# Kernel tuning notes

Measured on AMD Instinct MI355X. Metric: run time of the kernel, lower is better.

The kernel has to match this reference:

```python
import math
import jax
import jax.numpy as jnp
from jax import lax

D_MODEL = 1024
BATCH = 16
SEQ = 256
DEPTH = 2
DEC_BATCH = 4
DEC_SEQ = 4096
PAST_LEN = 256

GRID_W = 64
HEAD_DIM = 64
N_DIR = 2
ATT_WIDTH = 3 * D_MODEL // 8
ATT_HEADS = ATT_WIDTH // HEAD_DIM
ATT_KV_HEADS = 2
ATT_GROUP = ATT_HEADS // ATT_KV_HEADS
KV_WIDTH = ATT_KV_HEADS * HEAD_DIM
WINDOW = 128
ATT_BLOCK = 128
ATT_SCALE = HEAD_DIM ** -0.5
ROPE_BASE = 10000.0
SSD_WIDTH = 3 * D_MODEL // 8
SSD_HEADS = SSD_WIDTH // HEAD_DIM
SSD_STATE = 64
SSD_GROUPS = 2
SSD_CONV = 5
SSD_CHUNK = 128
SSD_CONV_CH = SSD_WIDTH + 2 * SSD_GROUPS * SSD_STATE
RWKV_WIDTH = D_MODEL // 4
RWKV_HEADS = RWKV_WIDTH // HEAD_DIM
RWKV_W_RANK = 64
RWKV_A_RANK = 64
RWKV_G_RANK = 128
RWKV_COLS = 3 * RWKV_WIDTH + RWKV_W_RANK + RWKV_A_RANK + RWKV_G_RANK
RWKV_GN_EPS = 64e-5
RWKV_SPLITS = (RWKV_WIDTH, 2 * RWKV_WIDTH, 3 * RWKV_WIDTH, 3 * RWKV_WIDTH + RWKV_W_RANK, 3 * RWKV_WIDTH + RWKV_W_RANK + RWKV_A_RANK)
IN_SIZES = (ATT_WIDTH, KV_WIDTH, KV_WIDTH, SSD_WIDTH, SSD_CONV_CH, N_DIR * SSD_HEADS, RWKV_COLS)
IN_COLS = sum(IN_SIZES)
IN_SPLITS = tuple(sum(IN_SIZES[:i + 1]) for i in range(len(IN_SIZES) - 1))
FFN_HIDDEN = -(-8 * D_MODEL // (3 * 256)) * 256
DEEPNORM_ALPHA = (2 * DEPTH) ** 0.25
DEEPNORM_BETA = (8 * DEPTH) ** -0.25
LN_EPS = 1e-5


def layer_norm(x, w, b):
    xf = x.astype(jnp.float32)
    mu = jnp.mean(xf, -1, keepdims=True)
    var = jnp.mean(jnp.square(xf - mu), -1, keepdims=True)
    return ((xf - mu) * lax.rsqrt(var + LN_EPS)).astype(x.dtype) * w + b


def adaln_modulation(cond, w_mod, b_mod):
    return (jax.nn.silu(cond) @ w_mod + b_mod)[:, None, :]


def two_way(t):
    return jnp.stack([t, t[:, ::-1]])


def orient(t):
    return jnp.stack([t[0], t[1][:, ::-1]])


def axial_rope(x):
    T = x.shape[1]
    rows = T // GRID_W
    row = jnp.repeat(jnp.arange(rows), GRID_W).astype(jnp.float32)
    col = jnp.tile(jnp.arange(GRID_W), rows).astype(jnp.float32)
    half = HEAD_DIM // 2
    inv_freq = 1.0 / (ROPE_BASE ** (jnp.arange(0, half, 2, dtype=jnp.float32) / half))

    def rotate(xa, pos):
        ang = pos[:, None] * inv_freq[None, :]
        cos = jnp.cos(ang)[None, :, None, :].astype(x.dtype)
        sin = jnp.sin(ang)[None, :, None, :].astype(x.dtype)
        x1, x2 = xa[..., : half // 2], xa[..., half // 2:]
        return jnp.concatenate([x1 * cos - x2 * sin, x2 * cos + x1 * sin], axis=-1)

    return jnp.concatenate([rotate(x[..., :half], row), rotate(x[..., half:], col)], axis=-1)


def context_attention(q, k, v, sink):
    B, S = q.shape[:2]
    nb = S // ATT_BLOCK
    qb = jnp.moveaxis(q.reshape(B, nb, ATT_BLOCK, ATT_KV_HEADS, ATT_GROUP, HEAD_DIM), 1, 0)
    sink_f = sink.astype(jnp.float32).reshape(1, ATT_KV_HEADS, ATT_GROUP, 1)
    vf = v.astype(jnp.float32)

    def one_block(qblk):
        s = jnp.einsum('bqhgd,bkhd->bhgqk', qblk, k, preferred_element_type=jnp.float32) * ATT_SCALE
        m = jnp.maximum(jnp.max(s, -1), sink_f)
        p = jnp.exp(s - m[..., None])
        den = jnp.sum(p, -1) + jnp.exp(sink_f - m)
        o = jnp.einsum('bhgqk,bkhd->bhgqd', p, vf) / den[..., None]
        return o.transpose(0, 3, 1, 2, 4)

    o = lax.map(one_block, qb)
    return jnp.moveaxis(o, 0, 1).reshape(B, S, ATT_WIDTH).astype(q.dtype)


def latent_attention(q, k, v, k_ctx, v_ctx, sink):
    B, T = q.shape[:2]
    nb = T // ATT_BLOCK
    qb = q.reshape(B, nb, ATT_BLOCK, ATT_KV_HEADS, ATT_GROUP, HEAD_DIM)

    def band(t):
        tp = jnp.pad(t, ((0, 0), (ATT_BLOCK, ATT_BLOCK), (0, 0), (0, 0)))
        tp = tp.reshape(B, nb + 2, ATT_BLOCK, ATT_KV_HEADS, HEAD_DIM)
        return jnp.concatenate([tp[:, :-2], tp[:, 1:-1], tp[:, 2:]], axis=2)

    kb, vb = band(k), band(v)
    blk = jnp.arange(nb)[:, None] * ATT_BLOCK
    q_pos = blk + jnp.arange(ATT_BLOCK)[None, :]
    k_pos = blk - ATT_BLOCK + jnp.arange(3 * ATT_BLOCK)[None, :]
    kp = k_pos[:, None, :]
    valid = (jnp.abs(q_pos[:, :, None] - kp) <= WINDOW) & (kp >= 0) & (kp < T)
    s_loc = jnp.einsum('bnqhgd,bnkhd->bnhgqk', qb, kb, preferred_element_type=jnp.float32) * ATT_SCALE
    s_loc = jnp.where(valid[None, :, None, None], s_loc, -jnp.inf)
    s_ctx = jnp.einsum('bnqhgd,bkhd->bnhgqk', qb, k_ctx, preferred_element_type=jnp.float32) * ATT_SCALE
    sink_f = sink.astype(jnp.float32).reshape(1, 1, ATT_KV_HEADS, ATT_GROUP, 1)
    m = jnp.maximum(jnp.maximum(jnp.max(s_loc, -1), jnp.max(s_ctx, -1)), sink_f)
    p_loc = jnp.exp(s_loc - m[..., None])
    p_ctx = jnp.exp(s_ctx - m[..., None])
    den = jnp.sum(p_loc, -1) + jnp.sum(p_ctx, -1) + jnp.exp(sink_f - m)
    o = (jnp.einsum('bnhgqk,bnkhd->bnhgqd', p_loc, vb.astype(jnp.float32))
         + jnp.einsum('bnhgqk,bkhd->bnhgqd', p_ctx, v_ctx.astype(jnp.float32))) / den[..., None]
    return o.transpose(0, 1, 4, 2, 3, 5).reshape(B, T, ATT_WIDTH).astype(q.dtype)


def centred_depthwise_conv(x, w, b):
    y = lax.conv_general_dilated(x, w[:, None, :].astype(x.dtype), window_strides=(1,),
                                 padding=[(SSD_CONV // 2, SSD_CONV // 2)],
                                 dimension_numbers=('NWC', 'WIO', 'NWC'),
                                 feature_group_count=x.shape[-1])
    return y + b


def segsum(a):
    L = a.shape[-1]
    cs = jnp.cumsum(a, axis=-1)
    diff = cs[..., :, None] - cs[..., None, :]
    return jnp.where(jnp.tril(jnp.ones((L, L), dtype=bool)), diff, -jnp.inf)


def ssd_chunked_scan(x, a, b, c, state0):
    B, T, H, P = x.shape
    nc = T // SSD_CHUNK
    x = x.reshape(B, nc, SSD_CHUNK, H, P)
    b = b.reshape(B, nc, SSD_CHUNK, H, -1)
    c = c.reshape(B, nc, SSD_CHUNK, H, -1)
    a = a.reshape(B, nc, SSD_CHUNK, H).transpose(0, 3, 1, 2)
    a_cum = jnp.cumsum(a, axis=-1)
    decay_in = jnp.exp(segsum(a))
    cb = jnp.einsum('bclhn,bcshn->bhcls', c, b)
    y_diag = jnp.einsum('bhcls,bcshp->bclhp', cb * decay_in, x)
    decay_to_end = jnp.exp(a_cum[..., -1:] - a_cum)
    chunk_states = jnp.einsum('bclhn,bhcl,bclhp->bchpn', b, decay_to_end, x)
    states = jnp.concatenate([state0[:, None], chunk_states], axis=1)
    chunk_decay = jnp.exp(segsum(jnp.pad(a_cum[..., -1], ((0, 0), (0, 0), (1, 0)))))
    states = jnp.einsum('bhzc,bchpn->bzhpn', chunk_decay, states)
    y_off = jnp.einsum('bclhn,bchpn,bhcl->bclhp', c, states[:, :-1], jnp.exp(a_cum))
    return (y_diag + y_off).reshape(B, T, H, P), states[:, -1]


def ssd_mixer(z, xbc, dt_raw, lp, state0):
    B, T, _ = z.shape
    f32 = jnp.float32
    xbc = jax.nn.silu(centred_depthwise_conv(xbc, lp['ssd_conv_w'], lp['ssd_conv_b'])).astype(f32)
    xs, bm, cm = jnp.split(xbc, [SSD_WIDTH, SSD_WIDTH + SSD_GROUPS * SSD_STATE], axis=-1)
    rep = SSD_HEADS // SSD_GROUPS
    xs = xs.reshape(B, T, SSD_HEADS, HEAD_DIM)
    bm = jnp.repeat(bm.reshape(B, T, SSD_GROUPS, SSD_STATE), rep, axis=2)
    cm = jnp.repeat(cm.reshape(B, T, SSD_GROUPS, SSD_STATE), rep, axis=2)
    dt = jnp.moveaxis(dt_raw.reshape(B, T, N_DIR, SSD_HEADS), 2, 0).astype(f32)
    dt = orient(jax.nn.softplus(dt + lp['ssd_dt_bias'][:, None, None, :].astype(f32)))
    a = -jnp.exp(lp['ssd_a_log'].astype(f32))
    x_s = two_way(xs) * dt[..., None]
    a_s = dt * a[:, None, None, :]
    y_s, fin = jax.vmap(ssd_chunked_scan)(x_s, a_s, two_way(bm), two_way(cm), state0.astype(f32))
    y = y_s[0] + y_s[1][:, ::-1] + lp['ssd_d'][:, None].astype(f32) * xs
    y = y.reshape(B, T, SSD_WIDTH) * jax.nn.silu(z.astype(f32))
    y = y * lax.rsqrt(jnp.mean(jnp.square(y), -1, keepdims=True) + LN_EPS) * lp['ssd_norm_w']
    return y.astype(z.dtype), fin


def bidir_token_shift(p):
    prev = jnp.pad(p, ((0, 0), (1, 0), (0, 0)))[:, :-1]
    nxt = jnp.pad(p, ((0, 0), (0, 1), (0, 0)))[:, 1:]
    return 0.5 * (prev + nxt)


def rwkv_mixer(p, lp, state0):
    B, T, _ = p.shape
    f32 = jnp.float32
    pf = p.astype(f32)
    pf = pf + lp['rwkv_mu'] * (bidir_token_shift(pf) - pf)
    r, k, v, wd, ad, gd = jnp.split(pf, RWKV_SPLITS, axis=-1)
    w_raw = lp['rwkv_w0'][:, None, None, :] + jnp.einsum('btr,drc->dbtc', jnp.tanh(wd), lp['rwkv_w_up'])
    decay = jnp.exp(-jnp.exp(-jax.nn.softplus(-w_raw) - 0.5))
    a = jax.nn.sigmoid(lp['rwkv_a0'][:, None, None, :] + jnp.einsum('btr,drc->dbtc', ad, lp['rwkv_a_up']))
    g = jax.nn.sigmoid(gd) @ lp['rwkv_g_up']

    def heads(t):
        return t.reshape(t.shape[:-1] + (RWKV_HEADS, HEAD_DIM))

    kk = heads(k * lp['rwkv_k_k'])
    kk = kk * lax.rsqrt(jnp.sum(kk * kk, -1, keepdims=True) + 1e-12)
    k_d = heads(k[None] * (1.0 + (a - 1.0) * lp['rwkv_k_a']))
    r_h, v_h = heads(r), heads(v)
    seq = (two_way(r_h), orient(heads(decay)), orient(k_d), two_way(v_h), two_way(kk), orient(heads(a)))
    seq = tuple(jnp.moveaxis(t, 2, 0) for t in seq)

    def step(S, inp):
        r_t, w_t, k_t, v_t, kk_t, a_t = inp
        sk = jnp.einsum('dbhvk,dbhk->dbhv', S, kk_t)
        S = (S * w_t[..., None, :] - sk[..., :, None] * (kk_t * a_t)[..., None, :]
             + v_t[..., :, None] * k_t[..., None, :])
        return S, jnp.einsum('dbhvk,dbhk->dbhv', S, r_t)

    fin, o = lax.scan(step, state0.astype(f32), seq)
    o = jnp.moveaxis(o, 0, 2)
    o = o[0] + o[1][:, ::-1]
    mu = jnp.mean(o, -1, keepdims=True)
# ... rest of the reference not shown
```

## Files before the change

### kernel.hip

```cpp
#include <hip/hip_runtime.h>
#include <hip/hip_cooperative_groups.h>
#include <stdint.h>
#include <stdio.h>
namespace cg = cooperative_groups;

#ifndef MEGA
#define MEGA 1
#endif

#define DI __device__ __forceinline__
typedef __attribute__((ext_vector_type(8))) short bf16x8;
typedef __attribute__((ext_vector_type(4))) float f32x4;
typedef unsigned short bf16_t;

constexpr int NTOK = 20480, NCTX = 4096;
constexpr int PROJ_LD = 2704, LR_LD = 1280, OUTS_LD = 1280, HID_LD = 2816;
constexpr size_t OFF_K = 20971520, OFF_V = 22020096, OFF_SSD = 23068672, OFF_RWKV = 24641536;
constexpr int TS = 16;
constexpr int RW0 = 1680;
constexpr int SMEM_BYTES = 73728;

DI float bf2f(bf16_t h) { return __uint_as_float(((unsigned)h) << 16); }
DI bf16_t f2bf(float f) { unsigned u = __float_as_uint(f); u += 0x7fffu + ((u >> 16) & 1u); return (bf16_t)(u >> 16); }
DI float sigmoidf_(float x) { return 1.f / (1.f + __expf(-x)); }
// ... 186 lines not shown
        ushort4 o;
        o.x = f2bf(v[i].x * (1.f + sc[i].x) + sh[i].x); o.y = f2bf(v[i].y * (1.f + sc[i].y) + sh[i].y);
        o.z = f2bf(v[i].z * (1.f + sc[i].z) + sh[i].z); o.w = f2bf(v[i].w * (1.f + sc[i].w) + sh[i].w);
        ((ushort4*)(p.hA + (size_t)tok * 1024))[lane + 64 * i] = o;
      }
    }
  }
}

template <class Epi>
DI void gemm_phase(const bf16_t* __restrict__ A0, int lda0, const bf16_t* __restrict__ A1, int lda1, int ksplit,
                   const bf16_t* __restrict__ B, int Mt, int Nt, int K, Epi epi, int bid, int nb, char* smem) {
  bf16_t* As = (bf16_t*)smem;
  bf16_t* Bs = As + 2 * 128 * 32;
  const int tid = my_tid(), lane = tid & 63, wv = tid >> 6, wm = wv >> 1, wn = wv & 1, r = lane & 15, q = lane >> 4;
  const int lrow = tid >> 2, lk = (tid & 3) * 8;
  const int lsw = (((tid & 3) ^ ((lrow >> 2) & 3)) * 8);
  const int fsw = ((q ^ ((r >> 2) & 3)) * 8);
  const int nk = K / 32;
  const int xcd = bid & 7, jb = bid >> 3, nbx = nb >> 3, mpx = Mt >> 3;
  const int ntx = mpx * Nt;
  for (int idx = jb; idx < ntx; idx += nbx) {
    const int g = idx / (4 * Nt), rem = idx - g * 4 * Nt;
    const int nt = rem >> 2, mt = xcd * mpx + g * 4 + (rem & 3);
    f32x4 acc[4][4];
#pragma unroll
    for (int i = 0; i < 4; ++i)
#pragma unroll
      for (int j = 0; j < 4; ++j) acc[i][j] = (f32x4){0.f, 0.f, 0.f, 0.f};
    uint4 a00, a01, b00, b01, a10, a11, b10, b11;
#define GLOAD(kt_, x0, x1, y0, y1) { int k0 = (kt_) * 32; const bf16_t* Ap = A0; int lda = lda0; int kk = k0; \
      if (k0 >= ksplit) { Ap = A1; lda = lda1; kk = k0 - ksplit; } \
      x0 = *(const uint4*)(Ap + (size_t)(mt * 128 + lrow) * lda + kk + lk); \
      x1 = *(const uint4*)(Ap + (size_t)(mt * 128 + lrow + 64) * lda + kk + lk); \
      y0 = *(const uint4*)(B + (size_t)(nt * 128 + lrow) * K + k0 + lk); \
      y1 = *(const uint4*)(B + (size_t)(nt * 128 + lrow + 64) * K + k0 + lk); }
#define LSTORE(buf_, x0, x1, y0, y1) { bf16_t* an = As + (buf_) * 128 * 32; bf16_t* bn = Bs + (buf_) * 128 * 32; \
      *(uint4*)(an + lrow * 32 + lsw) = x0; *(uint4*)(an + (lrow + 64) * 32 + lsw) = x1; \
      *(uint4*)(bn + lrow * 32 + lsw) = y0; *(uint4*)(bn + (lrow + 64) * 32 + lsw) = y1; }
    auto compute = [&](int buf) {
      const bf16_t* as = As + buf * 128 * 32;
      const bf16_t* bs = Bs + buf * 128 * 32;
      bf16x8 af[4], bfr[4];
#pragma unroll
      for (int i = 0; i < 4; ++i) af[i] = *(const bf16x8*)(as + (wm * 64 + i * 16 + r) * 32 + fsw);
#pragma unroll
      for (int j = 0; j < 4; ++j) bfr[j] = *(const bf16x8*)(bs + (wn * 64 + j * 16 + r) * 32 + fsw);
#pragma unroll
      for (int i = 0; i < 4; ++i)
#pragma unroll
        for (int j = 0; j < 4; ++j) acc[i][j] = __builtin_amdgcn_mfma_f32_16x16x32_bf16(af[i], bfr[j], acc[i][j], 0, 0, 0);
    };
    GLOAD(0, a00, a01, b00, b01);
    GLOAD(1, a10, a11, b10, b11);
    LSTORE(0, a00, a01, b00, b01);
    __syncthreads();
    for (int kt = 0; kt < nk; kt += 2) {
      if (kt + 2 < nk) GLOAD(kt + 2, a00, a01, b00, b01);
      compute(0);
      LSTORE(1, a10, a11, b10, b11);
      __syncthreads();
      if (kt + 3 < nk) GLOAD(kt + 3, a10, a11, b10, b11);
      compute(1);
      if (kt + 2 < nk) LSTORE(0, a00, a01, b00, b01);
      __syncthreads();
    }
    epi(acc, mt * 128 + wm * 64, nt * 128 + wn * 64, r, q);
  }
}

#define RAW_BARRIER() do { asm volatile("s_waitcnt lgkmcnt(0)" ::: "memory"); __builtin_amdgcn_s_barrier(); asm volatile("" ::: "memory"); } while (0)
template <class Epi>
DI void gemm_phase_dma(const bf16_t* __restrict__ A0, int lda0, const bf16_t* __restrict__ A1, int lda1, int ksplit,
                       const bf16_t* __restrict__ B, int Mt, int Nt, int K, Epi epi, int bid, int nb, char* smem) {
  bf16_t* Ls = (bf16_t*)smem;
  const int tid = my_tid(), lane = tid & 63, wv = tid >> 6, wm = wv >> 1, wn = wv & 1, r = lane & 15, q = lane >> 4;
  const int fsw = ((q ^ ((r >> 2) & 3)) * 8);
  const int lr_ = lane >> 2, ls_ = lane & 3;
  const int csrc = (ls_ ^ ((lr_ >> 2) & 3)) * 8;
  const int nk = K / 32;
  const int xcd = bid & 7, jb = bid >> 3, nbx = nb >> 3, mpx = Mt >> 3;
  const int ntx = mpx * Nt;
  const int wrow = __builtin_amdgcn_readfirstlane(wv) * 32;
  int mt = 0, nt = 0; size_t arow = 0; const bf16_t* bsrc = B;
  auto set_tile = [&](int idx_) {
    const int g = idx_ / (4 * Nt), rem = idx_ - g * 4 * Nt;
    nt = rem >> 2; mt = xcd * mpx + g * 4 + (rem & 3);
    arow = (size_t)(mt * 128 + wrow + lr_);
    bsrc = B + (size_t)(nt * 128 + wrow + lr_) * K + csrc;
  };
  int idx = jb;
  if (idx < ntx) set_tile(idx);
  bool primed = false;
  while (idx < ntx) {
    const int cmt = mt, cnt = nt;
    f32x4 acc[4][4];
#pragma unroll
    for (int i = 0; i < 4; ++i)
#pragma unroll
      for (int j = 0; j < 4; ++j) acc[i][j] = (f32x4){0.f, 0.f, 0.f, 0.f};
    auto glds = [&](int kt, int st) {
      const int k0 = kt * 32;
      const bf16_t* Ap = A0; int lda = lda0; int kk = k0;
      if (k0 >= ksplit) { Ap = A1; lda = lda1; kk = k0 - ksplit; }
      const bf16_t* asrc = Ap + arow * lda + kk + csrc;
      bf16_t* la = Ls + st * 8192 + wrow * 32;
      __builtin_amdgcn_global_load_lds((const unsigned*)asrc, (__attribute__((address_space(3))) unsigned*)la, 16, 0, 0);
      __builtin_amdgcn_global_load_lds((const unsigned*)(asrc + (size_t)16 * lda), (__attribute__((address_space(3))) unsigned*)(la + 16 * 32), 16, 0, 0);
      bf16_t* lb = la + 4096;
      __builtin_amdgcn_global_load_lds((const unsigned*)(bsrc + k0), (__attribute__((address_space(3))) unsigned*)lb, 16, 0, 0);
      __builtin_amdgcn_global_load_lds((const unsigned*)(bsrc + (size_t)16 * K + k0), (__attribute__((address_space(3))) unsigned*)(lb + 16 * 32), 16, 0, 0);
    };
    const unsigned aaddr0 = (unsigned)(size_t)smem + (unsigned)(((wm * 64 + r) * 32 + fsw) * 2);
    const unsigned baddr0 = (unsigned)(size_t)smem + 8192u + (unsigned)(((wn * 64 + r) * 32 + fsw) * 2);
    auto compute = [&](int st) {
      bf16x8 af0, af1, af2, af3, bf0, bf1, bf2, bf3;
      const unsigned aa = aaddr0 + (unsigned)st * 16384u, ba = baddr0 + (unsigned)st * 16384u;
      asm volatile("ds_read_b128 %0, %8\n\tds_read_b128 %1, %8 offset:1024\n\tds_read_b128 %2, %8 offset:2048\n\tds_read_b128 %3, %8 offset:3072\n\t"
                   "ds_read_b128 %4, %9\n\tds_read_b128 %5, %9 offset:1024\n\tds_read_b128 %6, %9 offset:2048\n\tds_read_b128 %7, %9 offset:3072\n\t"
                   "s_waitcnt lgkmcnt(0)"
                   : "=&v"(af0), "=&v"(af1), "=&v"(af2), "=&v"(af3), "=&v"(bf0), "=&v"(bf1), "=&v"(bf2), "=&v"(bf3)
                   : "v"(aa), "v"(ba) : "memory");
#define MF(i_, a_) acc[i_][0] = __builtin_amdgcn_mfma_f32_16x16x32_bf16(a_, bf0, acc[i_][0], 0, 0, 0); \
                   acc[i_][1] = __builtin_amdgcn_mfma_f32_16x16x32_bf16(a_, bf1, acc[i_][1], 0, 0, 0); \
                   acc[i_][2] = __builtin_amdgcn_mfma_f32_16x16x32_bf16(a_, bf2, acc[i_][2], 0, 0, 0); \
                   acc[i_][3] = __builtin_amdgcn_mfma_f32_16x16x32_bf16(a_, bf3, acc[i_][3], 0, 0, 0);
      MF(0, af0) MF(1, af1) MF(2, af2) MF(3, af3)
#undef MF
    };
    if (!primed) { asm volatile("s_waitcnt vmcnt(0)" ::: "memory"); glds(0, 0); glds(1, 1); primed = true; }
    else asm volatile("s_waitcnt vmcnt(0)" ::: "memory");
    int st = 0, st2 = 2;
    for (int kt = 0; kt < nk; ++kt) {
      if (kt + 1 < nk) asm volatile("s_waitcnt vmcnt(4)" ::: "memory");
      else asm volatile("s_waitcnt vmcnt(0)" ::: "memory");
      RAW_BARRIER();
      if (kt + 2 < nk) glds(kt + 2, st2);
      compute(st);
      st = (st == 2) ? 0 : st + 1;
      st2 = (st2 == 2) ? 0 : st2 + 1;
    }
    RAW_BARRIER();
    const int nidx = idx + nbx;
    if (nidx < ntx) { set_tile(nidx); glds(0, 0); glds(1, 1); }
    epi(acc, cmt * 128 + wm * 64, cnt * 128 + wn * 64, r, q);
    idx = nidx;
  }
}

template <class Epi>
DI void gemm_phase_dma256(const bf16_t* __restrict__ A, int lda, const bf16_t* __restrict__ B, int Mt, int Nt, int K, Epi epi, int bid, int nb, char* smem) {
  bf16_t* Ls = (bf16_t*)smem;
  const int tid = my_tid(), lane = tid & 63, wv = tid >> 6, wm = wv >> 1, wn = wv & 1, r = lane & 15, q = lane >> 4;
  const int fsw = ((q ^ ((r >> 2) & 3)) * 8);
  const int lr_ = lane >> 2, ls_ = lane & 3;
  const int csrc = (ls_ ^ ((lr_ >> 2) & 3)) * 8;
  const int nk = K / 32;
  const int xcd = bid & 7, jb = bid >> 3, nbx = nb >> 3, mpx = Mt >> 3;
  const int ntx = mpx * Nt;
  const int wvu = __builtin_amdgcn_readfirstlane(wv);
  const unsigned aaddr0 = (unsigned)(size_t)smem + (unsigned)(((wm * 128 + r) * 32 + fsw) * 2);
  const unsigned baddr0 = (unsigned)(size_t)smem + 16384u + (unsigned)(((wn * 64 + r) * 32 + fsw) * 2);
  int mt = 0, nt = 0; const bf16_t* asrc = A; const bf16_t* bsrc = B;
  auto set_tile = [&](int idx_) {
    const int g = idx_ / (2 * Nt), rem = idx_ - g * 2 * Nt;
    nt = rem >> 1; mt = xcd * mpx + g * 2 + (rem & 1);
    asrc = A + (size_t)(mt * 256 + wvu * 64 + lr_) * lda + csrc;
    bsrc = B + (size_t)(nt * 128 + wvu * 32 + lr_) * K + csrc;
  };
  int idx = jb;
  if (idx < ntx) set_tile(idx);
  bool primed = false;
  while (idx < ntx) {
    const int cmt = mt, cnt = nt;
    f32x4 accA[4][4], accB[4][4];
#pragma unroll
    for (int i = 0; i < 4; ++i)
#pragma unroll
      for (int j = 0; j < 4; ++j) { accA[i][j] = (f32x4){0.f, 0.f, 0.f, 0.f}; accB[i][j] = (f32x4){0.f, 0.f, 0.f, 0.f}; }
    auto glds = [&](int kt, int st) {
      const int k0 = kt * 32;
      bf16_t* la = Ls + st * 12288 + wvu * 64 * 32;
#pragma unroll
      for (int u = 0; u < 4; ++u)
        __builtin_amdgcn_global_load_lds((const unsigned*)(asrc + (size_t)(u * 16) * lda + k0), (__attribute__((address_space(3))) unsigned*)(la + u * 16 * 32), 16, 0, 0);
      bf16_t* lb = Ls + st * 12288 + 8192 + wvu * 32 * 32;
#pragma unroll
      for (int u = 0; u < 2; ++u)
        __builtin_amdgcn_global_load_lds((const unsigned*)(bsrc + (size_t)(u * 16) * K + k0), (__attribute__((address_space(3))) unsigned*)(lb + u * 16 * 32), 16, 0, 0);
    };
    auto compute = [&](int st) {
      bf16x8 af0, af1, af2, af3, bf0, bf1, bf2, bf3;
      const unsigned aa = aaddr0 + (unsigned)st * 24576u, ba = baddr0 + (unsigned)st * 24576u;
      asm volatile("ds_read_b128 %0, %8\n\tds_read_b128 %1, %8 offset:1024\n\tds_read_b128 %2, %8 offset:2048\n\tds_read_b128 %3, %8 offset:3072\n\t"
                   "ds_read_b128 %4, %9\n\tds_read_b128 %5, %9 offset:1024\n\tds_read_b128 %6, %9 offset:2048\n\tds_read_b128 %7, %9 offset:3072\n\t"
                   "s_waitcnt lgkmcnt(0)"
                   : "=&v"(af0), "=&v"(af1), "=&v"(af2), "=&v"(af3), "=&v"(bf0), "=&v"(bf1), "=&v"(bf2), "=&v"(bf3)
                   : "v"(aa), "v"(ba) : "memory");
#define MF(acc_, i_, a_) acc_[i_][0] = __builtin_amdgcn_mfma_f32_16x16x32_bf16(a_, bf0, acc_[i_][0], 0, 0, 0); \
                         acc_[i_][1] = __builtin_amdgcn_mfma_f32_16x16x32_bf16(a_, bf1, acc_[i_][1], 0, 0, 0); \
                         acc_[i_][2] = __builtin_amdgcn_mfma_f32_16x16x32_bf16(a_, bf2, acc_[i_][2], 0, 0, 0); \
                         acc_[i_][3] = __builtin_amdgcn_mfma_f32_16x16x32_bf16(a_, bf3, acc_[i_][3], 0, 0, 0);
      MF(accA, 0, af0) MF(accA, 1, af1) MF(accA, 2, af2) MF(accA, 3, af3)
      bf16x8 ag0, ag1, ag2, ag3;
      asm volatile("ds_read_b128 %0, %4 offset:4096\n\tds_read_b128 %1, %4 offset:5120\n\tds_read_b128 %2, %4 offset:6144\n\tds_read_b128 %3, %4 offset:7168\n\t"
                   "s_waitcnt lgkmcnt(0)"
                   : "=&v"(ag0), "=&v"(ag1), "=&v"(ag2), "=&v"(ag3) : "v"(aa) : "memory");
      MF(accB, 0, ag0) MF(accB, 1, ag1) MF(accB, 2, ag2) MF(accB, 3, ag3)
#undef MF
    };
    if (!primed) { asm volatile("s_waitcnt vmcnt(0)" ::: "memory"); glds(0, 0); glds(1, 1); primed = true; }
    else asm volatile("s_waitcnt vmcnt(0)" ::: "memory");
    int st = 0, st2 = 2;
    for (int kt = 0; kt < nk; ++kt) {
      if (kt + 1 < nk) asm volatile("s_waitcnt vmcnt(6)" ::: "memory");
      else asm volatile("s_waitcnt vmcnt(0)" ::: "memory");
      RAW_BARRIER();
      if (kt + 2 < nk) glds(kt + 2, st2);
      compute(st);
      __builtin_amdgcn_sched_barrier(0);
      st = (st == 2) ? 0 : st + 1;
      st2 = (st2 == 2) ? 0 : st2 + 1;
    }
    RAW_BARRIER();
    const int nidx = idx + nbx;
    if (nidx < ntx) { set_tile(nidx); glds(0, 0); glds(1, 1); }
    epi(accA, cmt * 256 + wm * 128, cnt * 128 + wn * 64, r, q);
    asm volatile("" ::: "memory");
    __builtin_amdgcn_sched_barrier(0);
    epi(accB, cmt * 256 + wm * 128 + 64, cnt * 128 + wn * 64, r, q);
    idx = nidx;
  }
}

struct Epi1 {
  const P& p; int l;
  DI void operator()(f32x4 (&acc)[4][4], int m0, int n0, int r, int q) const {
#pragma unroll
    for (int i = 0; i < 4; ++i)
#pragma unroll
      for (int e = 0; e < 4; ++e) {
        int row = m0 + i * 16 + q * 4 + e;
        asm volatile("" : "+v"(row));
        bf16_t* pr = p.proj + (size_t)row * PROJ_LD + n0 + r;
#pragma unroll
        for (int j = 0; j < 4; ++j) if (n0 + j * 16 + r < PROJ_LD) pr[j * 16] = f2bf(acc[i][j][e]);
      }
    if (m0 < NCTX && n0 >= 384 && n0 < 640) {
      float* cb = p.out + ((n0 < 512) ? OFF_K : OFF_V) + ((n0 - 384) & 127) + r;
#pragma unroll
      for (int i = 0; i < 4; ++i)
#pragma unroll
        for (int e = 0; e < 4; ++e) {
          int row = m0 + i * 16 + q * 4 + e;
          asm volatile("" : "+v"(row));
          float* cr = cb + ((size_t)((row >> 8) * 2 + l) * 256 + (row & 255)) * 128;
#pragma unroll
          for (int j = 0; j < 4; ++j) cr[j * 16] = acc[i][j][e];
        }
    }
  }
};
struct EpiLR {
  const P& p; int l;
  DI void operator()(f32x4 (&acc)[4][4], int m0, int n0, int r, int q) const {
#pragma unroll
    for (int i = 0; i < 4; ++i)
#pragma unroll
      for (int j = 0; j < 4; ++j) {
        int col = n0 + j * 16 + r;
        float bias = 0.f; bool sg = false;
        if (col < 512) { bias = p.rwkv_w0[l * 512 + col]; sg = true; }
        else if (col < 1024) { bias = p.rwkv_a0[l * 512 + (col - 512)]; sg = true; }
#pragma unroll
        for (int e = 0; e < 4; ++e) {
          int row = m0 + i * 16 + q * 4 + e;
          float v = acc[i][j][e] + bias;
          if (sg) v = sigmoidf_(v);
          p.lr[(size_t)row * LR_LD + col] = f2bf(v);
        }
      }
  }
};
struct EpiRes {
  const P& p; int l; int gate_off;
  DI void operator()(f32x4 (&acc)[4][4], int m0, int n0, int r, int q) const {
    int base, t, T, cj; tok_info(m0, base, t, T, cj);
    const float* g = p.mod + (size_t)(l * 5 + cj) * 6144 + gate_off;
#pragma unroll
    for (int i = 0; i < 4; ++i)
#pragma unroll
      for (int j = 0; j < 4; ++j) {
        int col = n0 + j * 16 + r;
        float gv = g[col];
#pragma unroll
        for (int e = 0; e < 4; ++e) {
          int row = m0 + i * 16 + q * 4 + e;
          float* xp = p.out + (size_t)row * 1024 + col;
          *xp = 1.41421356237f * (*xp) + gv * acc[i][j][e];
        }
      }
  }
};
struct EpiFfn {
  const P& p;
  DI void operator()(f32x4 (&acc)[4][4], int m0, int n0, int r, int q) const {
#pragma unroll
    for (int i = 0; i < 4; ++i)
#pragma unroll
      for (int jp = 0; jp < 4; jp += 2) {
        int hc = ((n0 + jp * 16) >> 1) + r;
#pragma unroll
        for (int e = 0; e < 4; ++e) {
          int row = m0 + i * 16 + q * 4 + e;
// ... 582 lines not shown
        for (int ks = 0; ks < 2; ++ks) {
          bf16x8 vb = *(const bf16x8*)(Vt + (dt * 16 + r) * 72 + ks * 32 + q * 8);
          O[dt] = __builtin_amdgcn_mfma_f32_16x16x32_bf16(Pa[ks], vb, O[dt], 0, 0, 0);
        }
    }
    __syncthreads();
  }
#pragma unroll
  for (int e = 0; e < 4; ++e) {
    float inv = 1.f / l_[e];
    int tok = base + q0 + wv * 16 + q * 4 + e;
#pragma unroll
    for (int dt = 0; dt < 4; ++dt)
      p.mixA[(size_t)tok * 384 + head * 64 + dt * 16 + r] = f2bf(O[dt][e] * inv);
  }
}

DI void rwkv_fix_phase(const P& p, int l, int bid, int nb) {
  const int tid = my_tid(), lane = tid & 63, wv = tid >> 6, r = lane & 15, q = lane >> 4;
  for (int item = bid; item < 32 * 32; item += nb) {
    const int ci = item >> 5, tile = item & 31;
    const int b = ci >> 3, h = (ci & 7) >> 1, d = ci & 1;
    const int base = NCTX + b * 4096, T = 4096;
    const int s0 = (T >> 1) + tile * 64 + wv * 16;
    bf16x8 af[2];
    {
      int sidx = s0 + r;
      int t = d ? (T - 1 - sidx) : sidx;
      const bf16_t* zp = p.proj + (size_t)(base + t) * PROJ_LD + RW0 + 768 + h * 64 + q * 8;
      af[0] = __builtin_bit_cast(bf16x8, *(const uint4*)(zp));
      af[1] = __builtin_bit_cast(bf16x8, *(const uint4*)(zp + 32));
    }
    f32x4 acc[4];
#pragma unroll
    for (int vt = 0; vt < 4; ++vt) {
      acc[vt] = (f32x4){0.f, 0.f, 0.f, 0.f};
#pragma unroll
      for (int ks = 0; ks < 2; ++ks) {
        const float* sp = p.smid + ((size_t)ci * 64 + vt * 16 + r) * 64 + ks * 32 + q * 8;
        float4 x0 = *(const float4*)(sp), x1 = *(const float4*)(sp + 4);
        bf16x8 bb;
        bb[0] = (short)f2bf(x0.x); bb[1] = (short)f2bf(x0.y); bb[2] = (short)f2bf(x0.z); bb[3] = (short)f2bf(x0.w);
        bb[4] = (short)f2bf(x1.x); bb[5] = (short)f2bf(x1.y); bb[6] = (short)f2bf(x1.z); bb[7] = (short)f2bf(x1.w);
        acc[vt] = __builtin_amdgcn_mfma_f32_16x16x32_bf16(af[ks], bb, acc[vt], 0, 0, 0);
      }
    }
#pragma unroll
    for (int e = 0; e < 4; ++e) {
      int sidx = s0 + q * 4 + e;
      int t = d ? (T - 1 - sidx) : sidx;
      bf16_t* op = p.outs + (size_t)(base + t) * OUTS_LD + d * 256 + h * 64 + r;
#pragma unroll
      for (int vt = 0; vt < 4; ++vt) op[vt * 16] = f2bf(bf2f(op[vt * 16]) + acc[vt][e]);
    }
  }
}

DI void mixers_phase(const P& p, int l, char* smem, int cidx) {
  __shared__ int s_item;
  const int n_rl = 384, n_sl = 48, n_rc = 512, n_sc = 192, n_al = 1536, n_ac = 384;
  const int n_mix = n_rl + n_sl + n_rc + n_sc + n_al + n_ac;
  const int total = n_mix + 2368;
  for (;;) {
    if (my_tid() == 0) s_item = (int)atomicAdd(&p.counters[cidx], 1u);
    __syncthreads();
    int it = s_item;
    __syncthreads();
    if (it >= total) { __builtin_amdgcn_s_setprio(0); break; }
    int kind, idx, rci = 0, rrg = 0, runit = 3;
    if (it < n_rl) { kind = 0; idx = it; runit = it >> 7; rci = (it & 127) >> 2; rrg = it & 3; }
    else if (it < n_rl + n_sl) { kind = 1; idx = it - n_rl; }
    else if (it < n_rl + n_sl + n_rc) { kind = 0; idx = it - n_rl - n_sl; rci = 32 + (idx >> 2); rrg = idx & 3; runit = 3; }
    else if (it < n_rl + n_sl + n_rc + n_sc) { kind = 1; idx = 48 + (it - n_rl - n_sl - n_rc); }
    else if (it < n_mix) { kind = 2; idx = it - (n_rl + n_sl + n_rc + n_sc); }
    else { kind = 3; idx = it - n_mix; }
    if (it < n_rl) __builtin_amdgcn_s_setprio(3); else if (it < n_rl + n_sl) __builtin_amdgcn_s_setprio(2); else __builtin_amdgcn_s_setprio(0);
    if (kind == 0) rwkv_item(p, l, rci, rrg, runit, smem);
    else if (kind == 1) ssd_item(p, l, idx, smem);
    else if (kind == 2) { attn_item(p, l, idx, smem); __syncthreads(); }
    else conv_rest_item(p, l, idx, (float*)smem);
  }
}

DI void combine_phase(const P& p, int l, int bid, int nb) {
  int wv = my_tid() >> 6, lane = my_tid() & 63;
  float cw[6][5], cb[6];
#pragma unroll
  for (int i = 0; i < 6; ++i) {
    cb[i] = p.ssd_conv_b[l * 640 + i * 64 + lane];
#pragma unroll
    for (int j = 0; j < 5; ++j) cw[i][j] = p.ssd_conv_w[(l * 5 + j) * 640 + i * 64 + lane];
  }
  for (int tok = bid * 4 + wv; tok < NTOK; tok += nb * 4) {
    int base, t, T, cj; tok_info(tok, base, t, T, cj);
    const bf16_t* os = p.outs + (size_t)tok * OUTS_LD;
    float ys[6]; float ssq = 0.f;
#pragma unroll
    for (int i = 0; i < 6; ++i) {
      if (i & 1) asm volatile("" ::: "memory");
      int ch = i * 64 + lane;
      float xs;
      {
        float acc_ = cb[i];
        const bf16_t* xp = p.proj + (size_t)tok * PROJ_LD + 1024 + ch;
#pragma unroll
        for (int j = 0; j < 5; ++j) {
          int tt = t + j - 2;
          bool ok = (tt >= 0) && (tt < T);
          float xv = bf2f(xp[ok ? (j - 2) * PROJ_LD : 0]);
          acc_ += ok ? cw[i][j] * xv : 0.f;
        }
        xs = siluf_(acc_);
      }
      float y = bf2f(os[512 + ch]) + bf2f(os[896 + ch]) + p.ssd_d[l * 6 + i] * xs;
      float z = bf2f(p.proj[(size_t)tok * PROJ_LD + 640 + ch]);
      y *= siluf_(z);
      ys[i] = y; ssq += y * y;
    }
    asm volatile("" ::: "memory");
    float rw[4];
#pragma unroll
    for (int hh = 0; hh < 4; ++hh) {
      asm volatile("" ::: "memory");
      int c = hh * 64 + lane;
      float o = bf2f(os[c]) + bf2f(os[256 + c]);
      float mu = wave_sum(o) * (1.f / 64.f);
      float dv = o - mu;
      float var = wave_sum(dv * dv) * (1.f / 64.f);
      o = dv * rsqrtf(var + 64e-5f) * p.rwkv_gn_w[l * 256 + c] + p.rwkv_gn_b[l * 256 + c];
      float rr = rw_mixed(p, l, tok, t, T, c), kx = rw_mixed(p, l, tok, t, T, 256 + c), vv = rw_mixed(p, l, tok, t, T, 512 + c);
      float a0 = bf2f(p.lr[(size_t)tok * LR_LD + 512 + c]), a1 = bf2f(p.lr[(size_t)tok * LR_LD + 768 + c]);
      float ka = p.rwkv_k_a[l * 256 + c];
      float kd = kx * (1.f + (a0 - 1.f) * ka) + kx * (1.f + (a1 - 1.f) * ka);
      float bsum = wave_sum(rr * kd * p.rwkv_r_k[l * 256 + c]);
      float gg = bf2f(p.lr[(size_t)tok * LR_LD + 1024 + c]);
      rw[hh] = (o + bsum * vv) * gg;
    }
    float rs = rsqrtf(wave_sum(ssq) * (1.f / 384.f) + 1e-5f);
    bf16_t* od = p.outs + (size_t)tok * OUTS_LD;
#pragma unroll
    for (int i = 0; i < 6; ++i) od[i * 64 + lane] = f2bf(ys[i] * rs * p.ssd_norm_w[l * 384 + i * 64 + lane]);
#pragma unroll
    for (int hh = 0; hh < 4; ++hh) od[384 + hh * 64 + lane] = f2bf(rw[hh]);
  }
}


#define XB_TMO      128
#define XB_XCNT(j)  (256  + 64 * (j))
#define XB_XSUB(j)  (1280 + 64 * (j))
#define XB_XGEN(j)  (2304 + 64 * (j))
#define XB_TOP      3328
#define XB_TOPGEN   3392
#define XCD_BAR_WORDS 3456
#define XB_SPIN_CAP (1u << 22)
#define LAS __attribute__((address_space(3)))
DI unsigned xb_ld(unsigned* p)              { return __hip_atomic_load(p, __ATOMIC_RELAXED, __HIP_MEMORY_SCOPE_AGENT); }
DI unsigned xb_add(unsigned* p, unsigned v) { return __hip_atomic_fetch_add(p, v, __ATOMIC_RELAXED, __HIP_MEMORY_SCOPE_AGENT); }
DI unsigned xb_xcc_id() { return (unsigned)__builtin_amdgcn_s_getreg((3 << 11) | 20) & 0xFu; }
#define XB_SPIN(cond, bar) do { unsigned _sp = 0; while (cond) { __builtin_amdgcn_s_sleep(1); \
    if ((++_sp & 255u) == 0u) { if (xb_ld(&(bar)[XB_TMO])) break; if (_sp > XB_SPIN_CAP) { atomicAdd(&(bar)[XB_TMO], 1u); break; } } } } while (0)
struct XcdBarrier { unsigned* bar; unsigned x; volatile LAS unsigned* st; };
DI XcdBarrier xcd_barrier_post(unsigned* bar, volatile LAS unsigned* st) {
  XcdBarrier b; b.bar = bar; b.x = xb_xcc_id(); b.st = st;
  if (threadIdx.x == 0) (void)xb_add(&bar[XB_XCNT(b.x)], 1u);
  return b;
}
DI void xcd_barrier_complete(unsigned* bar, unsigned x, unsigned& nloc, unsigned& nx) {
  const unsigned G = gridDim.x * gridDim.y * gridDim.z;
  unsigned sum, cnt, mine, sp = 0u;
  for (;;) {
    sum = 0u; cnt = 0u; mine = 0u;
#pragma unroll
    for (unsigned j = 0; j < 16; ++j) { const unsigned c = xb_ld(&bar[XB_XCNT(j)]); sum += c; cnt += (c > 0u) ? 1u : 0u; mine = (j == x) ? c : mine; }
    if (sum == G) break;
    __builtin_amdgcn_s_sleep(1);
    if ((++sp & 255u) == 0u) { if (xb_ld(&bar[XB_TMO])) break; if (sp > XB_SPIN_CAP) { atomicAdd(&bar[XB_TMO], 1u); break; } }
  }
  nloc = mine > 0u ? mine : 1u; nx = cnt > 0u ? cnt : 1u;
}
DI void xcd_barrier(const XcdBarrier& b) {
  asm volatile("s_waitcnt vmcnt(0)" ::: "memory");
  __syncthreads();
  if (threadIdx.x == 0) {
    unsigned* bar = b.bar;
    __builtin_amdgcn_s_waitcnt(0);
    unsigned nloc = b.st[0], nx = b.st[1];
    if (nloc == 0u) { xcd_barrier_complete(bar, b.x, nloc, nx); b.st[0] = nloc; b.st[1] = nx; }
    const unsigned old = xb_add(&bar[XB_XSUB(b.x)], 1u);
    const unsigned gen = old / nloc;
    if (old + 1u == (gen + 1u) * nloc) {
      __builtin_amdgcn_fence(__ATOMIC_RELEASE, "agent");
      asm volatile("s_waitcnt vmcnt(0)" ::: "memory");
      const unsigned og = xb_add(&bar[XB_TOP], 1u);
      const unsigned tg = og / nx;
      if (og + 1u == (tg + 1u) * nx) xb_add(&bar[XB_TOPGEN], 1u);
      else XB_SPIN(xb_ld(&bar[XB_TOPGEN]) == tg, bar);
      __builtin_amdgcn_fence(__ATOMIC_ACQUIRE, "agent");
      xb_add(&bar[XB_XGEN(b.x)], 1u);
      asm volatile("s_waitcnt vmcnt(0)" ::: "memory");
    } else {
      XB_SPIN(xb_ld(&bar[XB_XGEN(b.x)]) == gen, bar);
      __builtin_amdgcn_fence(__ATOMIC_ACQUIRE, "agent");
      asm volatile("s_waitcnt vmcnt(0)" ::: "memory");
    }
  }
  __syncthreads();
}

constexpr int NPHASE = 24;
DI void run_phase(const P& p, int ph, int bid, int nb, char* smem) {
  if (ph == 0) { phase0(p, bid, nb, (float*)smem); return; }
  if (ph == 23) { lnmod_phase(p, 2, 1, 0, -1, bid, nb); return; }
  int l = (ph - 1) / 11, s = (ph - 1) % 11;
  switch (s) {
    case 0:
      if (l == 0) lnmod_phase(p, 0, 0, 0, 0, bid, nb);
      else lnmod_phase(p, 2, 0, 1, 0, bid, nb);
      break;
    case 1: gemm_phase_dma256(p.hA, 1024, p.Win + (size_t)l * 2816 * 1024, 80, 22, 1024, Epi1{p, l}, bid, nb, smem); break;
    case 2: prepA_phase(p, l, bid, nb); break;
    case 3: gemm_phase_dma(p.Alr, 256, p.Alr, 256, 1 << 30, p.Wlr + (size_t)l * 1280 * 256, 160, 10, 256, EpiLR{p, l}, bid, nb, smem); break;
    case 4: mixers_phase(p, l, smem, l); break;
    case 5: rwkv_fix_phase(p, l, bid, nb); break;
    case 6: combine_phase(p, l, bid, nb); break;
    case 7: gemm_phase_dma(p.mixA, 384, p.outs, OUTS_LD, 384, p.Wout, 160, 8, 1024, EpiRes{p, l, 2048}, bid, nb, smem); break;
    case 8: lnmod_phase(p, 1, l, l, 3072, bid, nb); break;
    case 9: gemm_phase_dma256(p.hA, 1024, p.Wffi, 80, 44, 1024, EpiFfn{p}, bid, nb, smem); break;
    case 10: gemm_phase_dma(p.hidden, HID_LD, p.hidden, HID_LD, 1 << 30, p.Wffo, 160, 8, 2816, EpiRes{p, l, 5120}, bid, nb, smem); break;
// ... 76 lines not shown
```

Before: 3.495 ms.

## Vectorize combine phase to 8-wide channel lanes and drop cross-tile GEMM prefetch

The combine phase now has each lane handle 8 contiguous channels through 16-byte loads and stores, in place of one scalar bf16 per lane. Per-layer weights are hoisted into registers. Group-norm and head sums use short DPP reductions over 8-lane groups instead of full-wave sums, and the RWKV token-shift mixing is inlined. Separately, both DMA GEMM loops drop the prefetch of the next tile's first K-slices during the epilogue and restart the pipeline for each tile. That simplifies the code but may expose load latency at each tile boundary.

New measurement: 3.271 ms. 1.07x faster.

```diff
diff --git a/kernel.hip b/kernel.hip
--- a/kernel.hip
+++ b/kernel.hip
@@ -292,23 +292,16 @@
   const int xcd = bid & 7, jb = bid >> 3, nbx = nb >> 3, mpx = Mt >> 3;
   const int ntx = mpx * Nt;
   const int wrow = __builtin_amdgcn_readfirstlane(wv) * 32;
-  int mt = 0, nt = 0; size_t arow = 0; const bf16_t* bsrc = B;
-  auto set_tile = [&](int idx_) {
-    const int g = idx_ / (4 * Nt), rem = idx_ - g * 4 * Nt;
-    nt = rem >> 2; mt = xcd * mpx + g * 4 + (rem & 3);
-    arow = (size_t)(mt * 128 + wrow + lr_);
-    bsrc = B + (size_t)(nt * 128 + wrow + lr_) * K + csrc;
-  };
-  int idx = jb;
-  if (idx < ntx) set_tile(idx);
-  bool primed = false;
-  while (idx < ntx) {
-    const int cmt = mt, cnt = nt;
+  for (int idx = jb; idx < ntx; idx += nbx) {
+    const int g = idx / (4 * Nt), rem = idx - g * 4 * Nt;
+    const int nt = rem >> 2, mt = xcd * mpx + g * 4 + (rem & 3);
     f32x4 acc[4][4];
 #pragma unroll
     for (int i = 0; i < 4; ++i)
 #pragma unroll
       for (int j = 0; j < 4; ++j) acc[i][j] = (f32x4){0.f, 0.f, 0.f, 0.f};
+    const size_t arow = (size_t)(mt * 128 + wrow + lr_);
+    const bf16_t* bsrc = B + (size_t)(nt * 128 + wrow + lr_) * K + csrc;
     auto glds = [&](int kt, int st) {
       const int k0 = kt * 32;
       const bf16_t* Ap = A0; int lda = lda0; int kk = k0;
@@ -338,8 +331,9 @@
       MF(0, af0) MF(1, af1) MF(2, af2) MF(3, af3)
 #undef MF
     };
-    if (!primed) { asm volatile("s_waitcnt vmcnt(0)" ::: "memory"); glds(0, 0); glds(1, 1); primed = true; }
-    else asm volatile("s_waitcnt vmcnt(0)" ::: "memory");
+    asm volatile("s_waitcnt vmcnt(0)" ::: "memory");
+    glds(0, 0);
+    glds(1, 1);
     int st = 0, st2 = 2;
     for (int kt = 0; kt < nk; ++kt) {
       if (kt + 1 < nk) asm volatile("s_waitcnt vmcnt(4)" ::: "memory");
@@ -351,10 +345,7 @@
       st2 = (st2 == 2) ? 0 : st2 + 1;
     }
     RAW_BARRIER();
-    const int nidx = idx + nbx;
-    if (nidx < ntx) { set_tile(nidx); glds(0, 0); glds(1, 1); }
-    epi(acc, cmt * 128 + wm * 64, cnt * 128 + wn * 64, r, q);
-    idx = nidx;
+    epi(acc, mt * 128 + wm * 64, nt * 128 + wn * 64, r, q);
   }
 }
 
@@ -371,23 +362,16 @@
   const int wvu = __builtin_amdgcn_readfirstlane(wv);
   const unsigned aaddr0 = (unsigned)(size_t)smem + (unsigned)(((wm * 128 + r) * 32 + fsw) * 2);
   const unsigned baddr0 = (unsigned)(size_t)smem + 16384u + (unsigned)(((wn * 64 + r) * 32 + fsw) * 2);
-  int mt = 0, nt = 0; const bf16_t* asrc = A; const bf16_t* bsrc = B;
-  auto set_tile = [&](int idx_) {
-    const int g = idx_ / (2 * Nt), rem = idx_ - g * 2 * Nt;
-    nt = rem >> 1; mt = xcd * mpx + g * 2 + (rem & 1);
-    asrc = A + (size_t)(mt * 256 + wvu * 64 + lr_) * lda + csrc;
-    bsrc = B + (size_t)(nt * 128 + wvu * 32 + lr_) * K + csrc;
-  };
-  int idx = jb;
-  if (idx < ntx) set_tile(idx);
-  bool primed = false;
-  while (idx < ntx) {
-    const int cmt = mt, cnt = nt;
+  for (int idx = jb; idx < ntx; idx += nbx) {
+    const int g = idx / (2 * Nt), rem = idx - g * 2 * Nt;
+    const int nt = rem >> 1, mt = xcd * mpx + g * 2 + (rem & 1);
     f32x4 accA[4][4], accB[4][4];
 #pragma unroll
     for (int i = 0; i < 4; ++i)
 #pragma unroll
       for (int j = 0; j < 4; ++j) { accA[i][j] = (f32x4){0.f, 0.f, 0.f, 0.f}; accB[i][j] = (f32x4){0.f, 0.f, 0.f, 0.f}; }
+    const bf16_t* asrc = A + (size_t)(mt * 256 + wvu * 64 + lr_) * lda + csrc;
+    const bf16_t* bsrc = B + (size_t)(nt * 128 + wvu * 32 + lr_) * K + csrc;
     auto glds = [&](int kt, int st) {
       const int k0 = kt * 32;
       bf16_t* la = Ls + st * 12288 + wvu * 64 * 32;
@@ -419,8 +403,9 @@
       MF(accB, 0, ag0) MF(accB, 1, ag1) MF(accB, 2, ag2) MF(accB, 3, ag3)
 #undef MF
     };
-    if (!primed) { asm volatile("s_waitcnt vmcnt(0)" ::: "memory"); glds(0, 0); glds(1, 1); primed = true; }
-    else asm volatile("s_waitcnt vmcnt(0)" ::: "memory");
+    asm volatile("s_waitcnt vmcnt(0)" ::: "memory");
+    glds(0, 0);
+    glds(1, 1);
     int st = 0, st2 = 2;
     for (int kt = 0; kt < nk; ++kt) {
       if (kt + 1 < nk) asm volatile("s_waitcnt vmcnt(6)" ::: "memory");
@@ -433,13 +418,10 @@
       st2 = (st2 == 2) ? 0 : st2 + 1;
     }
     RAW_BARRIER();
-    const int nidx = idx + nbx;
-    if (nidx < ntx) { set_tile(nidx); glds(0, 0); glds(1, 1); }
-    epi(accA, cmt * 256 + wm * 128, cnt * 128 + wn * 64, r, q);
+    epi(accA, mt * 256 + wm * 128, nt * 128 + wn * 64, r, q);
     asm volatile("" ::: "memory");
     __builtin_amdgcn_sched_barrier(0);
-    epi(accB, cmt * 256 + wm * 128 + 64, cnt * 128 + wn * 64, r, q);
-    idx = nidx;
+    epi(accB, mt * 256 + wm * 128 + 64, nt * 128 + wn * 64, r, q);
   }
 }
 
@@ -1188,69 +1170,101 @@
   }
 }
 
+DI void unpack8(uint4 u, float (&f)[8]) {
+  f[0] = __uint_as_float(u.x << 16); f[1] = __uint_as_float(u.x & 0xffff0000u);
+  f[2] = __uint_as_float(u.y << 16); f[3] = __uint_as_float(u.y & 0xffff0000u);
+  f[4] = __uint_as_float(u.z << 16); f[5] = __uint_as_float(u.z & 0xffff0000u);
+  f[6] = __uint_as_float(u.w << 16); f[7] = __uint_as_float(u.w & 0xffff0000u);
+}
+DI float red8c(float x) { x += dpp_f<0xB1>(x); x += dpp_f<0x4E>(x); x += dpp_f<0x141>(x); return x; }
+DI void ld8(const float* q, float (&f)[8]) { float4 a = *(const float4*)q, b = *(const float4*)(q + 4); f[0] = a.x; f[1] = a.y; f[2] = a.z; f[3] = a.w; f[4] = b.x; f[5] = b.y; f[6] = b.z; f[7] = b.w; }
 DI void combine_phase(const P& p, int l, int bid, int nb) {
   int wv = my_tid() >> 6, lane = my_tid() & 63;
-  float cw[6][5], cb[6];
-#pragma unroll
-  for (int i = 0; i < 6; ++i) {
-    cb[i] = p.ssd_conv_b[l * 640 + i * 64 + lane];
-#pragma unroll
-    for (int j = 0; j < 5; ++j) cw[i][j] = p.ssd_conv_w[(l * 5 + j) * 640 + i * 64 + lane];
-  }
+  const bool sl = lane < 48, rl = lane < 32;
+  const int cs = (sl ? lane : 0) * 8;
+  const int cr = (rl ? lane : 0) * 8;
+  float cw[5][8], cb[8], nw[8];
+#pragma unroll
+  for (int j = 0; j < 5; ++j) ld8(p.ssd_conv_w + (l * 5 + j) * 640 + cs, cw[j]);
+  ld8(p.ssd_conv_b + l * 640 + cs, cb);
+  ld8(p.ssd_norm_w + l * 384 + cs, nw);
+  const float Dh = p.ssd_d[l * 6 + (cs >> 6)];
+  float mur[8], muk[8], muv[8], ka[8], rk[8], gw[8], gb[8];
+  ld8(p.rwkv_mu + l * 1024 + cr, mur); ld8(p.rwkv_mu + l * 1024 + 256 + cr, muk); ld8(p.rwkv_mu + l * 1024 + 512 + cr, muv);
+  ld8(p.rwkv_k_a + l * 256 + cr, ka); ld8(p.rwkv_r_k + l * 256 + cr, rk); ld8(p.rwkv_gn_w + l * 256 + cr, gw); ld8(p.rwkv_gn_b + l * 256 + cr, gb);
   for (int tok = bid * 4 + wv; tok < NTOK; tok += nb * 4) {
     int base, t, T, cj; tok_info(tok, base, t, T, cj);
     const bf16_t* os = p.outs + (size_t)tok * OUTS_LD;
-    float ys[6]; float ssq = 0.f;
-#pragma unroll
-    for (int i = 0; i < 6; ++i) {
-      if (i & 1) asm volatile("" ::: "memory");
-      int ch = i * 64 + lane;
-      float xs;
-      {
-        float acc_ = cb[i];
-        const bf16_t* xp = p.proj + (size_t)tok * PROJ_LD + 1024 + ch;
-#pragma unroll
-        for (int j = 0; j < 5; ++j) {
-          int tt = t + j - 2;
-          bool ok = (tt >= 0) && (tt < T);
-          float xv = bf2f(xp[ok ? (j - 2) * PROJ_LD : 0]);
-          acc_ += ok ? cw[i][j] * xv : 0.f;
-        }
-        xs = siluf_(acc_);
-      }
-      float y = bf2f(os[512 + ch]) + bf2f(os[896 + ch]) + p.ssd_d[l * 6 + i] * xs;
-      float z = bf2f(p.proj[(size_t)tok * PROJ_LD + 640 + ch]);
-      y *= siluf_(z);
-      ys[i] = y; ssq += y * y;
+    const bf16_t* pj = p.proj + (size_t)tok * PROJ_LD;
+    float ys[8]; float ssq = 0.f;
+    {
+      float acc[8];
+#pragma unroll
+      for (int e = 0; e < 8; ++e) acc[e] = cb[e];
+#pragma unroll
+      for (int j = 0; j < 5; ++j) {
+        int tt = t + j - 2;
+        bool ok = (tt >= 0) && (tt < T);
+        float x[8];
+        unpack8(*(const uint4*)(pj + (ok ? (j - 2) * PROJ_LD : 0) + 1024 + cs), x);
+#pragma unroll
+        for (int e = 0; e < 8; ++e) acc[e] += ok ? cw[j][e] * x[e] : 0.f;
+      }
+      float yf[8], yb[8], z[8];
+      unpack8(*(const uint4*)(os + 512 + cs), yf); unpack8(*(const uint4*)(os + 896 + cs), yb); unpack8(*(const uint4*)(pj + 640 + cs), z);
+#pragma unroll
+      for (int e = 0; e < 8; ++e) {
+        float y = (yf[e] + yb[e] + Dh * siluf_(acc[e])) * siluf_(z[e]);
+        y = sl ? y : 0.f;
+        ys[e] = y; ssq += y * y;
+      }
     }
     asm volatile("" ::: "memory");
-    float rw[4];
-#pragma unroll
-    for (int hh = 0; hh < 4; ++hh) {
-      asm volatile("" ::: "memory");
-      int c = hh * 64 + lane;
-      float o = bf2f(os[c]) + bf2f(os[256 + c]);
-      float mu = wave_sum(o) * (1.f / 64.f);
-      float dv = o - mu;
-      float var = wave_sum(dv * dv) * (1.f / 64.f);
-      o = dv * rsqrtf(var + 64e-5f) * p.rwkv_gn_w[l * 256 + c] + p.rwkv_gn_b[l * 256 + c];
-      float rr = rw_mixed(p, l, tok, t, T, c), kx = rw_mixed(p, l, tok, t, T, 256 + c), vv = rw_mixed(p, l, tok, t, T, 512 + c);
-      float a0 = bf2f(p.lr[(size_t)tok * LR_LD + 512 + c]), a1 = bf2f(p.lr[(size_t)tok * LR_LD + 768 + c]);
-      float ka = p.rwkv_k_a[l * 256 + c];
-      float kd = kx * (1.f + (a0 - 1.f) * ka) + kx * (1.f + (a1 - 1.f) * ka);
-      float bsum = wave_sum(rr * kd * p.rwkv_r_k[l * 256 + c]);
-      float gg = bf2f(p.lr[(size_t)tok * LR_LD + 1024 + c]);
-      rw[hh] = (o + bsum * vv) * gg;
+    float rw[8];
+    {
+      float of[8], ob[8], o[8];
+      unpack8(*(const uint4*)(os + cr), of); unpack8(*(const uint4*)(os + 256 + cr), ob);
+      float s1 = 0.f;
+#pragma unroll
+      for (int e = 0; e < 8; ++e) { o[e] = of[e] + ob[e]; s1 += o[e]; }
+      float mu = red8c(s1) * (1.f / 64.f);
+      float s2 = 0.f;
+#pragma unroll
+      for (int e = 0; e < 8; ++e) { o[e] -= mu; s2 += o[e] * o[e]; }
+      float rstd = rsqrtf(red8c(s2) * (1.f / 64.f) + 64e-5f);
+      const bf16_t* pr = pj + RW0 + cr;
+      const int om = (t > 0) ? -PROJ_LD : 0, on = (t < T - 1) ? PROJ_LD : 0;
+      const float fm = (t > 0) ? 0.5f : 0.f, fn = (t < T - 1) ? 0.5f : 0.f;
+      float c_[8], m_[8], n_[8], rr[8], kx[8], vv[8];
+      unpack8(*(const uint4*)(pr), c_); unpack8(*(const uint4*)(pr + om), m_); unpack8(*(const uint4*)(pr + on), n_);
+#pragma unroll
+      for (int e = 0; e < 8; ++e) rr[e] = c_[e] + mur[e] * (fm * m_[e] + fn * n_[e] - c_[e]);
+      unpack8(*(const uint4*)(pr + 256), c_); unpack8(*(const uint4*)(pr + 256 + om), m_); unpack8(*(const uint4*)(pr + 256 + on), n_);
+#pragma unroll
+      for (int e = 0; e < 8; ++e) kx[e] = c_[e] + muk[e] * (fm * m_[e] + fn * n_[e] - c_[e]);
+      unpack8(*(const uint4*)(pr + 512), c_); unpack8(*(const uint4*)(pr + 512 + om), m_); unpack8(*(const uint4*)(pr + 512 + on), n_);
+#pragma unroll
+      for (int e = 0; e < 8; ++e) vv[e] = c_[e] + muv[e] * (fm * m_[e] + fn * n_[e] - c_[e]);
+      const bf16_t* lp = p.lr + (size_t)tok * LR_LD;
+      float a0[8], a1[8], g[8];
+      unpack8(*(const uint4*)(lp + 512 + cr), a0); unpack8(*(const uint4*)(lp + 768 + cr), a1); unpack8(*(const uint4*)(lp + 1024 + cr), g);
+      float bs = 0.f;
+#pragma unroll
+      for (int e = 0; e < 8; ++e) {
+        float kd = kx[e] * (1.f + (a0[e] - 1.f) * ka[e]) + kx[e] * (1.f + (a1[e] - 1.f) * ka[e]);
+        bs += rr[e] * kd * rk[e];
+      }
+      float bsum = red8c(bs);
+#pragma unroll
+      for (int e = 0; e < 8; ++e) rw[e] = (o[e] * rstd * gw[e] + gb[e] + bsum * vv[e]) * g[e];
     }
     float rs = rsqrtf(wave_sum(ssq) * (1.f / 384.f) + 1e-5f);
     bf16_t* od = p.outs + (size_t)tok * OUTS_LD;
-#pragma unroll
-    for (int i = 0; i < 6; ++i) od[i * 64 + lane] = f2bf(ys[i] * rs * p.ssd_norm_w[l * 384 + i * 64 + lane]);
-#pragma unroll
-    for (int hh = 0; hh < 4; ++hh) od[384 + hh * 64 + lane] = f2bf(rw[hh]);
-  }
-}
-
+    if (sl) *(uint4*)(od + cs) = make_uint4(pack_bf2(ys[0] * rs * nw[0], ys[1] * rs * nw[1]), pack_bf2(ys[2] * rs * nw[2], ys[3] * rs * nw[3]),
+                                            pack_bf2(ys[4] * rs * nw[4], ys[5] * rs * nw[5]), pack_bf2(ys[6] * rs * nw[6], ys[7] * rs * nw[7]));
+    if (rl) *(uint4*)(od + 384 + cr) = make_uint4(pack_bf2(rw[0], rw[1]), pack_bf2(rw[2], rw[3]), pack_bf2(rw[4], rw[5]), pack_bf2(rw[6], rw[7]));
+  }
+}
 
 #define XB_TMO      128
 #define XB_XCNT(j)  (256  + 64 * (j))
```
